# Performance work log

Hardware: AMD Instinct MI355X
Metric: run time of the kernel (lower is better)

Reference implementation:

```python
import math
import jax
import jax.numpy as jnp
from jax import lax

D_MODEL = 1024
BATCH = 2
SEQ = 8192
DEPTH = 4

GRID_W = 64
CTX_LEN = 256
D_MIX = D_MODEL
W_GROUP = D_MIX // 4
EPS = 1e-6
CONV_W = 3
ROPE_BASE = 10000.0

ML_HEADS = 4
ML_DH = W_GROUP // ML_HEADS
ML_CHUNK = 64

MLA_HEADS = 4
MLA_NOPE = 64
MLA_ROPE = 32
MLA_V = W_GROUP // MLA_HEADS
MLA_Q_LORA = 256
MLA_KV_LORA = 128
ATTN_BLOCK = 128

SSD_HEADDIM = 64
SSD_HEADS = W_GROUP // SSD_HEADDIM
SSD_GROUPS = 2
SSD_STATE = 128
SSD_CHUNK = 64

S5_GROUP = 16
S5_NGROUPS = W_GROUP // S5_GROUP
S5_STATE = 64

D_FF = 2816

ML_COLS = 4 * W_GROUP + 4 * ML_HEADS
MLA_COLS = MLA_Q_LORA + MLA_KV_LORA + MLA_ROPE
SSD_COLS = 2 * W_GROUP + 2 * SSD_GROUPS * SSD_STATE + 2 * SSD_HEADS
S5_COLS = W_GROUP
P_IN = ML_COLS + MLA_COLS + SSD_COLS + S5_COLS
SPLIT_IN = (ML_COLS, ML_COLS + MLA_COLS, ML_COLS + MLA_COLS + SSD_COLS)


def rmsnorm(x, g):
    x32 = x.astype(jnp.float32)
    y = x32 * lax.rsqrt(jnp.mean(x32 * x32, axis=-1, keepdims=True) + EPS)
    return (y * g.astype(jnp.float32)).astype(x.dtype)


def modulate(h, shift, scale):
    return h * (1 + scale) + shift


def dwconv(x, w, b=None):
    pad = (CONV_W - 1) // 2
    y = lax.conv_general_dilated(x, w[:, None, :].astype(x.dtype), window_strides=(1,),
                                 padding=((pad, pad),), dimension_numbers=('NWC', 'WIO', 'NWC'),
                                 feature_group_count=x.shape[-1])
    return y if b is None else y + b


def axial_rope_tables(n_tokens, dim):
    rows = n_tokens // GRID_W
    row = jnp.broadcast_to(jnp.arange(rows)[:, None], (rows, GRID_W)).reshape(-1).astype(jnp.float32)
    col = jnp.broadcast_to(jnp.arange(GRID_W)[None, :], (rows, GRID_W)).reshape(-1).astype(jnp.float32)
    n_freq = dim // 4
    inv = ROPE_BASE ** (-jnp.arange(n_freq, dtype=jnp.float32) / n_freq)
    ang = jnp.concatenate([row[:, None] * inv, col[:, None] * inv], axis=-1)
    return jnp.cos(ang), jnp.sin(ang)


def apply_rope(x, cos, sin):
    x1, x2 = jnp.split(x.astype(jnp.float32), 2, axis=-1)
    cs, sn = cos[:, None, :], sin[:, None, :]
    return jnp.concatenate([x1 * cs - x2 * sn, x1 * sn + x2 * cs], axis=-1).astype(x.dtype)


def mlstm_chunked(q, k, v, ig, lf, state):
    bsz, nh, T, dh = q.shape
    nc = T // ML_CHUNK

    def to_chunks(a):
        return jnp.moveaxis(a.reshape(a.shape[:2] + (nc, ML_CHUNK) + a.shape[3:]), 2, 0)

    mask = jnp.tril(jnp.ones((ML_CHUNK, ML_CHUNK), dtype=bool))

    def step(carry, blk):
        C, n, m = carry
        qb, kb, vb, ib, fb = blk
        b = jnp.cumsum(fb, axis=-1)
        dmat = jnp.where(mask, b[..., :, None] - b[..., None, :] + ib[..., None, :], -jnp.inf)
        inter = b + m[..., None]
        m_t = jnp.maximum(inter, jnp.max(dmat, axis=-1))
        w_inter = jnp.exp(inter - m_t)
        s = jnp.einsum('bhtd,bhsd->bhts', qb, kb) * jnp.exp(dmat - m_t[..., None])
        num = jnp.einsum('bhts,bhse->bhte', s, vb) + w_inter[..., None] * jnp.einsum('bhtd,bhde->bhte', qb, C)
        den = jnp.sum(s, axis=-1) + w_inter * jnp.einsum('bhtd,bhd->bht', qb, n)
        h = num / jnp.maximum(jnp.abs(den), jnp.exp(-m_t))[..., None]
        b_last = b[..., -1]
        w_log = b_last[..., None] - b + ib
        m_new = jnp.maximum(b_last + m, jnp.max(w_log, axis=-1))
        decay = jnp.exp(b_last + m - m_new)
        w_s = jnp.exp(w_log - m_new[..., None])
        C = decay[..., None, None] * C + jnp.einsum('bhs,bhsd,bhse->bhde', w_s, kb, vb)
        n = decay[..., None] * n + jnp.einsum('bhs,bhsd->bhd', w_s, kb)
        return (C, n, m_new), h

    state, h = lax.scan(step, state, tuple(to_chunks(a) for a in (q, k, v, ig, lf)))
    return jnp.moveaxis(h, 0, 2).reshape(bsz, nh, T, dh), state


def mlstm_mixer(pc, pl, gate_bias, norm_g):
    def prep(p):
        q, k, v, o, g = jnp.split(p, [W_GROUP, 2 * W_GROUP, 3 * W_GROUP, 4 * W_GROUP], axis=-1)
        bsz, T = p.shape[:2]

        def heads(a):
            return jnp.moveaxis(a.astype(jnp.float32).reshape(bsz, T, ML_HEADS, ML_DH), 2, 1)

        g = jnp.moveaxis(g.astype(jnp.float32).reshape(bsz, T, 4, ML_HEADS) + gate_bias, 1, 3)
        return heads(q), heads(k) * ML_DH ** -0.5, heads(v), o, g

    qc, kc, vc, oc, gc = prep(pc)
    ql, kl, vl, ol, gl = prep(pl)
    bsz = pl.shape[0]
    zero = (jnp.zeros((bsz, ML_HEADS, ML_DH, ML_DH), jnp.float32),
            jnp.zeros((bsz, ML_HEADS, ML_DH), jnp.float32),
            jnp.zeros((bsz, ML_HEADS), jnp.float32))
    flip = lambda a: jnp.flip(a, axis=2)
    hc_sum, hl_sum = 0.0, 0.0
    for d in range(2):
        ctx_args = (qc, kc, vc, gc[:, 2 * d], jax.nn.log_sigmoid(gc[:, 2 * d + 1]))
        lat_args = (ql, kl, vl, gl[:, 2 * d], jax.nn.log_sigmoid(gl[:, 2 * d + 1]))
        if d == 1:
            ctx_args = tuple(flip(a) for a in ctx_args)
            lat_args = tuple(flip(a) for a in lat_args)
        hc, st = mlstm_chunked(*ctx_args, zero)
        hl, _ = mlstm_chunked(*lat_args, st)
        if d == 1:
            hc, hl = flip(hc), flip(hl)
        hc_sum = hc_sum + hc
        hl_sum = hl_sum + hl

    def out(h, o):
        bsz_, _, T, _ = h.shape
        h = rmsnorm(jnp.moveaxis(h, 1, 2), norm_g.reshape(ML_HEADS, ML_DH)).reshape(bsz_, T, W_GROUP)
        return (h * jax.nn.sigmoid(o.astype(jnp.float32))).astype(o.dtype)

    return out(hc_sum, oc), out(hl_sum, ol)


def mla_mixer(pc, pl, q_norm, kv_norm, w_uq, w_ukv, cos, sin):
    scale = (MLA_NOPE + MLA_ROPE) ** -0.5

    def project(p, rotate):
        cq, ckv, kr = jnp.split(p, [MLA_Q_LORA, MLA_Q_LORA + MLA_KV_LORA], axis=-1)
        bsz, T = p.shape[:2]
        q = (rmsnorm(cq, q_norm) @ w_uq).reshape(bsz, T, MLA_HEADS, MLA_NOPE + MLA_ROPE)
        kv = (rmsnorm(ckv, kv_norm) @ w_ukv).reshape(bsz, T, MLA_HEADS, MLA_NOPE + MLA_V)
        q_nope, q_rope = jnp.split(q, [MLA_NOPE], axis=-1)
        k_nope, v = jnp.split(kv, [MLA_NOPE], axis=-1)
        kr = kr[:, :, None, :]
        if rotate:
            q_rope = apply_rope(q_rope, cos, sin)
            kr = apply_rope(kr, cos, sin)
        q = jnp.concatenate([q_nope, q_rope], axis=-1)
        k = jnp.concatenate([k_nope, jnp.broadcast_to(kr, k_nope.shape[:-1] + (MLA_ROPE,))], axis=-1)
        return q, k, v

    def attend(q, k, v):
        s = jnp.einsum('bqhd,bkhd->bhqk', q, k).astype(jnp.float32) * scale
        p = jax.nn.softmax(s, axis=-1).astype(v.dtype)
        return jnp.einsum('bhqk,bkhd->bqhd', p, v)

    qc, kc, vc = project(pc, False)
    ql, kl, vl = project(pl, True)
    bsz, Tc = pc.shape[:2]
    T = pl.shape[1]
    yc = attend(qc, kc, vc).reshape(bsz, Tc, W_GROUP)
    k_all = jnp.concatenate([kl, kc], axis=1)
    v_all = jnp.concatenate([vl, vc], axis=1)
    nb = T // ATTN_BLOCK
    qb = jnp.moveaxis(ql.reshape(bsz, nb, ATTN_BLOCK, MLA_HEADS, MLA_NOPE + MLA_ROPE), 1, 0)
    yl = lax.map(lambda qq: attend(qq, k_all, v_all), qb)
    yl = jnp.moveaxis(yl, 0, 1).reshape(bsz, T, W_GROUP)
    return yc, yl


def ssd_chunked(q, k, v, la, S):
    bsz, nh, T, _ = q.shape
    nc = T // SSD_CHUNK

    def to_chunks(a):
        return jnp.moveaxis(a.reshape(a.shape[:2] + (nc, SSD_CHUNK) + a.shape[3:]), 2, 0)

    mask = jnp.tril(jnp.ones((SSD_CHUNK, SSD_CHUNK), dtype=bool))

    def step(S, blk):
        qb, kb, vb, lb = blk
        cs = jnp.cumsum(lb, axis=-1)
        decay = jnp.exp(jnp.where(mask, cs[..., :, None] - cs[..., None, :], -jnp.inf))
        y = jnp.einsum('bhts,bhsp->bhtp', jnp.einsum('bhtn,bhsn->bhts', qb, kb) * decay, vb) \
            + jnp.exp(cs)[..., None] * jnp.einsum('bhtn,bhnp->bhtp', qb, S)
        w_s = jnp.exp(cs[..., -1:] - cs)
        S = jnp.exp(cs[..., -1])[..., None, None] * S + jnp.einsum('bhs,bhsn,bhsp->bhnp', w_s, kb, vb)
        return S, y

    S, y = lax.scan(step, S, tuple(to_chunks(a) for a in (q, k, v, la)))
    return jnp.moveaxis(y, 0, 2).reshape(bsz, nh, T, v.shape[-1]), S


def ssd_mixer(pc, pl, conv_w, conv_b, a_log, dt_bias, d_skip, norm_g):
    gn = SSD_GROUPS * SSD_STATE
    rep = SSD_HEADS // SSD_GROUPS

    def prep(p):
        z, xbc, dt = jnp.split(p, [W_GROUP, 2 * W_GROUP + 2 * gn], axis=-1)
        xbc = jax.nn.silu(dwconv(xbc, conv_w, conv_b)).astype(jnp.float32)
        xs, bm, cm = jnp.split(xbc, [W_GROUP, W_GROUP + gn], axis=-1)
        bsz, T = p.shape[:2]
        xs = jnp.moveaxis(xs.reshape(bsz, T, SSD_HEADS, SSD_HEADDIM), 2, 1)
        bm = jnp.repeat(jnp.moveaxis(bm.reshape(bsz, T, SSD_GROUPS, SSD_STATE), 2, 1), rep, axis=1)
        cm = jnp.repeat(jnp.moveaxis(cm.reshape(bsz, T, SSD_GROUPS, SSD_STATE), 2, 1), rep, axis=1)
        dt = jax.nn.softplus(dt.astype(jnp.float32).reshape(bsz, T, 2, SSD_HEADS) + dt_bias)
        return z, xs, bm, cm, jnp.moveaxis(dt, 1, 3)

    zc, xc, bc, cc, dtc = prep(pc)
    zl, xl, bl, cl, dtl = prep(pl)
    bsz = pl.shape[0]
    zero = jnp.zeros((bsz, SSD_HEADS, SSD_STATE, SSD_HEADDIM), jnp.float32)
    flip = lambda a: jnp.flip(a, axis=2)
    yc = d_skip[:, None, None] * xc
    yl = d_skip[:, None, None] * xl
    for d in range(2):
        A = -jnp.exp(a_log[d])[:, None]
        ctx_args = (cc, bc * dtc[:, d, ..., None], xc, dtc[:, d] * A)
        lat_args = (cl, bl * dtl[:, d, ..., None], xl, dtl[:, d] * A)
        if d == 1:
            ctx_args = tuple(flip(a) for a in ctx_args)
            lat_args = tuple(flip(a) for a in lat_args)
        hc, S = ssd_chunked(*ctx_args, zero)
        hl, _ = ssd_chunked(*lat_args, S)
        if d == 1:
            hc, hl = flip(hc), flip(hl)
        yc = yc + hc
        yl = yl + hl

    def out(y, z):
        bsz_, _, T, _ = y.shape
        y = jnp.moveaxis(y, 1, 2).reshape(bsz_, T, W_GROUP)
        return rmsnorm(y * jax.nn.silu(z.astype(jnp.float32)), norm_g).astype(z.dtype)

# ... rest of the reference not shown
```

## Files before the change

kernel.hip:

```cpp
#include <hip/hip_runtime.h>
#include <hip/hip_cooperative_groups.h>
#include <cstdio>
#include <cstdint>
namespace cg = cooperative_groups;

#ifndef PROBE_MASK
#define PROBE_MASK 63
#endif
#ifndef ZERO_FILL
#define ZERO_FILL 0
#endif
#ifndef MULTI_LAUNCH
#define MULTI_LAUNCH 0
#endif

typedef unsigned short bf16_t;
typedef short bf16x8 __attribute__((ext_vector_type(8)));
typedef float f32x4 __attribute__((ext_vector_type(4)));
typedef unsigned u32x4 __attribute__((ext_vector_type(4)));
typedef unsigned u32x2 __attribute__((ext_vector_type(2)));
#define DI __device__ __forceinline__
#define MFMA16(a, b, c) __builtin_amdgcn_mfma_f32_16x16x32_bf16((a), (b), (c), 0, 0, 0)

constexpr int NB = 2, T = 8192, TC = 256, NL = 4;
constexpr int NLAT = NB * T, NROW = NLAT + NB * TC;
constexpr int TALL = T + TC;
constexpr int PINP = 2816;
constexpr int C_MLQ = 0, C_MLK = 256, C_MLV = 512, C_MLO = 768, C_CQ = 1040, C_CKV = 1296, C_KR = 1424,
              C_Z = 1456, C_XBC = 1712, C_S5 = 2488;
constexpr int NCH = 132;
constexpr int DFF = 2816;

constexpr size_t SZ_WIN = (size_t)NL * 2816 * 1024 * 2, SZ_WUQ = (size_t)NL * 384 * 256 * 2, SZ_WUKV = (size_t)NL * 512 * 128 * 2,
                 SZ_WGLU = (size_t)NL * 256 * 256 * 2, SZ_WOUT = (size_t)NL * 1024 * 1024 * 2, SZ_WUP = (size_t)NL * 5632 * 1024 * 2,
                 SZ_WDN = (size_t)NL * 1024 * 2816 * 2, SZ_MOD = (size_t)NL * 3 * 6144 * 4, SZ_CTX = (size_t)512 * 1024 * 4,
                 SZ_HY = (size_t)NROW * 1024 * 2, SZ_GML = (size_t)NROW * 16 * 4, SZ_DTR = (size_t)NROW * 8 * 4, SZ_SSQ = (size_t)NROW * 4 * 4,
                 SZ_QRAW = (size_t)NROW * 384 * 2, SZ_KH = (size_t)NB * 4 * TALL * 64 * 2 + (size_t)NB * TALL * 32 * 2, SZ_VT = (size_t)NB * 4 * 64 * TALL * 2,
                 SZ_S5S = (size_t)NB * 16 * 2 * NCH * 128 * 4, SZ_MLM = (size_t)16 * NCH * 32 * 4, SZ_SSA = (size_t)16 * NCH * 32 * 4,
                 SZ_P = (size_t)NROW * PINP * 2, SZ_MLS = (size_t)16 * NCH * 4160 * 4, SZ_SSDS = (size_t)16 * NCH * 8192 * 4;
constexpr size_t OFF_WIN = 0, OFF_WUQ = OFF_WIN + SZ_WIN, OFF_WUKV = OFF_WUQ + SZ_WUQ, OFF_WGLU = OFF_WUKV + SZ_WUKV,
                 OFF_WOUT = OFF_WGLU + SZ_WGLU, OFF_WUP = OFF_WOUT + SZ_WOUT, OFF_WDN = OFF_WUP + SZ_WUP, OFF_MOD = OFF_WDN + SZ_WDN,
                 OFF_CTX = OFF_MOD + SZ_MOD, OFF_HY = OFF_CTX + SZ_CTX, OFF_GML = OFF_HY + SZ_HY, OFF_DTR = OFF_GML + SZ_GML,
                 OFF_SSQ = OFF_DTR + SZ_DTR, OFF_QRAW = OFF_SSQ + SZ_SSQ, OFF_KH = OFF_QRAW + SZ_QRAW, OFF_VT = OFF_KH + SZ_KH,
                 OFF_S5S = OFF_VT + SZ_VT, OFF_MLM = OFF_S5S + SZ_S5S, OFF_SSA = OFF_MLM + SZ_MLM,
                 OFF_R = ((OFF_SSA + SZ_SSA + 255) / 256) * 256, OFF_P = OFF_R, OFF_MLS = OFF_P + SZ_P, OFF_SSDS = OFF_MLS + SZ_MLS,
                 WS_NEED = OFF_SSDS + SZ_SSDS;
static_assert((size_t)NROW * 5632 * 2 <= SZ_P + SZ_MLS + SZ_SSDS, "UG overlay");

constexpr size_t OFF_KR = OFF_KH + (size_t)NB * 4 * TALL * 64 * 2;
struct Params {
  const float *x, *c, *ctx, *c_ctx, *w_mod, *b_mod, *norm1, *norm2, *w_in, *ml_gate_bias, *ml_norm, *mla_q_norm, *mla_kv_norm,
      *mla_w_uq, *mla_w_ukv, *ssd_conv_w, *ssd_conv_b, *ssd_a_log, *ssd_dt_bias, *ssd_d, *ssd_norm, *s5_a_re, *s5_a_im, *s5_log_dt,
      *s5_b_re, *s5_b_im, *s5_c_re, *s5_c_im, *s5_d, *s5_w_glu, *w_out, *ffn_w_up, *ffn_conv_w, *ffn_w_down, *final_norm;
  float* xb;
  char* ws;
  int ph_lo, ph_hi;
};

typedef __bf16 hbf16x2 __attribute__((ext_vector_type(2)));
typedef float f32x2 __attribute__((ext_vector_type(2)));
DI bf16_t f2bf(float x) { return __builtin_bit_cast(bf16_t, (__bf16)x); }
DI float bf2f(bf16_t v) { return __uint_as_float(((unsigned)v) << 16); }
DI unsigned pack2(float lo, float hi) { f32x2 v = {lo, hi}; return __builtin_bit_cast(unsigned, __builtin_convertvector(v, hbf16x2)); }
DI float bflo(unsigned w) { return __uint_as_float(w << 16); }
DI float bfhi(unsigned w) { return __uint_as_float(w & 0xffff0000u); }
DI float silu_f(float x) { return x / (1.f + __expf(-x)); }
DI float sigm_f(float x) { return 1.f / (1.f + __expf(-x)); }
DI float softplus_f(float x) { return fmaxf(x, 0.f) + log1pf(__expf(-fabsf(x))); }
DI float logsigm_f(float x) { return fminf(x, 0.f) - log1pf(__expf(-fabsf(x))); }
DI float gelu_tanh_f(float x) { float u = 0.7978845608f * (x + 0.044715f * x * x * x); return x * sigm_f(2.f * u); }
DI float wave_sum(float v) { for (int o = 32; o; o >>= 1) v += __shfl_xor(v, o); return v; }
DI float wave_max(float v) { for (int o = 32; o; o >>= 1) v = fmaxf(v, __shfl_xor(v, o)); return v; }
DI float wave_incl_scan(float v, int lane) { for (int o = 1; o < 64; o <<= 1) { float t = __shfl_up(v, o); if (lane >= o) v += t; } return v; }
DI float red16_max(float v) { v = fmaxf(v, __shfl_xor(v, 1)); v = fmaxf(v, __shfl_xor(v, 2)); v = fmaxf(v, __shfl_xor(v, 4)); v = fmaxf(v, __shfl_xor(v, 8)); return v; }
DI float red16_sum(float v) { v += __shfl_xor(v, 1); v += __shfl_xor(v, 2); v += __shfl_xor(v, 4); v += __shfl_xor(v, 8); return v; }
DI bf16x8 ld_frag(const bf16_t* p) { return *(const bf16x8*)p; }
DI bf16x8 mk_frag(unsigned a, unsigned b, unsigned c, unsigned d) { u32x4 u = {a, b, c, d}; return __builtin_bit_cast(bf16x8, u); }
DI bf16x8 frag_from_f32(const float* p, float sgn) {
  float4 a = *(const float4*)p, b = *(const float4*)(p + 4);
  return mk_frag(pack2(a.x * sgn, a.y * sgn), pack2(a.z * sgn, a.w * sgn), pack2(b.x * sgn, b.y * sgn), pack2(b.z * sgn, b.w * sgn));
}
DI int ltid() { int t = threadIdx.x; asm volatile("" : "+v"(t)); return t; }
DI int row_of(int b, int part, int t) { return part ? NLAT + b * TC + t : b * T + t; }

DI void tr_tile(const float* __restrict__ src, int K, int N, bf16_t* __restrict__ dst, const float* gain, int glo, int ghi, int tk, int tn, float* tile) {
  const int tid = ltid(), c4 = tid & 15, rq = tid >> 4;
  const bool vec = (N & 3) == 0;
#pragma unroll
  for (int rr = 0; rr < 4; ++rr) {
    const int r = rr * 16 + rq, k = tk * 64 + r, n = tn * 64 + c4 * 4;
    float4 v;
    if (vec && n + 3 < N) v = *(const float4*)(src + (size_t)k * N + n);
    else { v.x = n < N ? src[(size_t)k * N + n] : 0.f; v.y = n + 1 < N ? src[(size_t)k * N + n + 1] : 0.f; v.z = n + 2 < N ? src[(size_t)k * N + n + 2] : 0.f; v.w = n + 3 < N ? src[(size_t)k * N + n + 3] : 0.f; }
    if (gain && k >= glo && k < ghi) { const float g = gain[k - glo]; v.x *= g; v.y *= g; v.z *= g; v.w *= g; }
    *(float4*)(tile + r * 68 + c4 * 4) = v;
  }
  __syncthreads();
#pragma unroll
  for (int q = 0; q < 2; ++q) {
    const int id = tid + 256 * q, n = id >> 3, k0 = (id & 7) * 8;
    u32x4 o;
    o.x = pack2(tile[(k0 + 0) * 68 + n], tile[(k0 + 1) * 68 + n]); o.y = pack2(tile[(k0 + 2) * 68 + n], tile[(k0 + 3) * 68 + n]);
    o.z = pack2(tile[(k0 + 4) * 68 + n], tile[(k0 + 5) * 68 + n]); o.w = pack2(tile[(k0 + 6) * 68 + n], tile[(k0 + 7) * 68 + n]);
    *(u32x4*)(dst + (size_t)(tn * 64 + n) * K + tk * 64 + k0) = o;
  }
  __syncthreads();
}

constexpr int TR_PER_LAYER = 3128, P0_TR = NL * TR_PER_LAYER, P0_MOD = NL * 96, P0_CPX = NLAT * 1024 / 4096, P0_CPC = 512 * 1024 / 4096;
constexpr int P0_ZERO = (int)((WS_NEED - OFF_HY + 65535) / 65536);
constexpr int P0_ITEMS = P0_TR + P0_MOD + P0_CPX + P0_CPC + (ZERO_FILL ? P0_ZERO : 0);

DI void p0_item(const Params& p, int item, char* smem) {
  const int tid = ltid();
  if (item < P0_MOD) {
    const int l = item / 96, cb = item % 96, cl = tid & 63, kq = tid >> 6;
    float* sv = (float*)smem;
    float* red = sv + 3072;
    for (int i = tid; i < 1024; i += 256) { sv[i] = silu_f(p.c[i]); sv[1024 + i] = silu_f(p.c[1024 + i]); sv[2048 + i] = silu_f(p.c_ctx[i]); }
    __syncthreads();
    const int col = cb * 64 + cl; const float* W = p.w_mod + (size_t)l * 1024 * 6144 + col;
    float a0 = 0.f, a1 = 0.f, a2 = 0.f;
#pragma unroll 16
    for (int k = kq * 256; k < kq * 256 + 256; ++k) { const float w = W[(size_t)k * 6144]; a0 += sv[k] * w; a1 += sv[1024 + k] * w; a2 += sv[2048 + k] * w; }
    red[(kq * 3 + 0) * 64 + cl] = a0; red[(kq * 3 + 1) * 64 + cl] = a1; red[(kq * 3 + 2) * 64 + cl] = a2;
    __syncthreads();
    if (tid < 192) {
      const int s = tid >> 6; const float bm = p.b_mod[l * 6144 + col];
      const float v = red[(0 * 3 + s) * 64 + cl] + red[(1 * 3 + s) * 64 + cl] + red[(2 * 3 + s) * 64 + cl] + red[(3 * 3 + s) * 64 + cl] + bm;
      ((float*)(p.ws + OFF_MOD))[(size_t)(l * 3 + s) * 6144 + col] = v;
    }
    __syncthreads();
// ... 682 lines not shown
    for (int ns = 0; ns < 4; ++ns) {
      f32x4 a = {0.f, 0.f, 0.f, 0.f}, bq = {0.f, 0.f, 0.f, 0.f};
#pragma unroll
      for (int ks = 0; ks < 2; ++ks) a = MFMA16(ld_frag(Sb + (16 * w + l15) * 72 + ks * 32 + g4 * 8), ld_frag(Xt + (16 * ns + l15) * 72 + ks * 32 + g4 * 8), a);
#pragma unroll
      for (int ks = 0; ks < 4; ++ks) bq = MFMA16(ld_frag(Cm + (16 * w + l15) * 136 + ks * 32 + g4 * 8), frag_from_f32(St + (16 * ns + l15) * 128 + ks * 32 + g4 * 8, 1.f), bq);
#pragma unroll
      for (int j = 0; j < 4; ++j) ys[ns][j] += a[j] + __expf(ci[j]) * bq[j];
    }
  }
  bf16_t* Y = (bf16_t*)(p.ws + OFF_HY); float* SSQ = (float*)(p.ws + OFF_SSQ);
  const float dsk = p.ssd_d[l * 4 + h];
#pragma unroll
  for (int j = 0; j < 4; ++j) {
    const int i = 16 * w + 4 * g4 + j, row = row0 + i; float ss = 0.f;
#pragma unroll
    for (int ns = 0; ns < 4; ++ns) {
      const int pp = 16 * ns + l15;
      const float xv = bf2f(Xt[pp * 72 + i]);
      const float z = bf2f(P[(size_t)row * PINP + C_Z + h * 64 + pp]);
      const float g = (ys[ns][j] + dsk * xv) * silu_f(z);
      ss += g * g; Y[(size_t)row * 1024 + 512 + h * 64 + pp] = f2bf(g);
    }
    ss = red16_sum(ss);
    if (l15 == 0) SSQ[(size_t)h * NROW + row] = ss;
  }
  __syncthreads();
}

struct S5Par { float are, aim, bre[16], bim[16]; };
DI void s5_params(const Params& p, int l, int dir, int g, int n, S5Par& q, float& dtv, float& lre, float& lim) {
  const int ai = ((l * 2 + dir) * 16 + g) * 64 + n;
  lre = fminf(p.s5_a_re[ai], -1e-4f); lim = p.s5_a_im[ai];
  dtv = __expf(p.s5_log_dt[(l * 2 + dir) * 16 + g]);
  const float mag = __expf(lre * dtv), ang = lim * dtv;
  q.are = mag * cosf(ang); q.aim = mag * sinf(ang);
  const float den = lre * lre + lim * lim;
  const float fre = ((q.are - 1.f) * lre + q.aim * lim) / den, fim = (q.aim * lre - (q.are - 1.f) * lim) / den;
  const float* br = p.s5_b_re + ((size_t)(l * 16 + g) * 64 + n) * 16; const float* bi = p.s5_b_im + ((size_t)(l * 16 + g) * 64 + n) * 16;
#pragma unroll
  for (int j = 0; j < 16; ++j) { q.bre[j] = fre * br[j] - fim * bi[j]; q.bim[j] = fre * bi[j] + fim * br[j]; }
}
DI void s5_step(const S5Par& q, const bf16_t* us, int s, float& xr, float& xi) {
  const u32x4 a0 = *(const u32x4*)(us + s * 16), a1 = *(const u32x4*)(us + s * 16 + 8);
  const unsigned uw[8] = {a0.x, a0.y, a0.z, a0.w, a1.x, a1.y, a1.z, a1.w};
  float br = 0.f, bi = 0.f;
#pragma unroll
  for (int j = 0; j < 8; ++j) { const float a = bflo(uw[j]), c = bfhi(uw[j]); br += q.bre[2 * j] * a + q.bre[2 * j + 1] * c; bi += q.bim[2 * j] * a + q.bim[2 * j + 1] * c; }
  const float nr = q.are * xr - q.aim * xi + br, ni = q.are * xi + q.aim * xr + bi;
  xr = nr; xi = ni;
}
DI void s5_p1(const Params& p, int l, int item, char* smem) {
  const int lane = ltid() & 63, wi = item * 4 + __builtin_amdgcn_readfirstlane(ltid() >> 6);
  const int tcg = wi % NCH; int r = wi / NCH; const int dir = r & 1; r >>= 1; const int g = r & 15, b = r >> 4;
  int part, tc, row0; chunk_geom(tcg, b, part, tc, row0);
  const int c = chain_slot(dir, part, tc);
  S5Par q; float dtv, lre, lim; s5_params(p, l, dir, g, lane, q, dtv, lre, lim);
  const bf16_t* up = (const bf16_t*)(p.ws + OFF_P) + (size_t)(row0 + lane) * PINP + C_S5 + g * 16;
  bf16_t* us = (bf16_t*)smem + __builtin_amdgcn_readfirstlane(ltid() >> 6) * 1024;
  *(u32x4*)(us + lane * 16) = *(const u32x4*)up; *(u32x4*)(us + lane * 16 + 8) = *(const u32x4*)(up + 8);
  float xr = 0.f, xi = 0.f;
  for (int st = 0; st < 64; ++st) { const int s = dir ? 63 - st : st; s5_step(q, us, s, xr, xi); }
  float* S = (float*)(p.ws + OFF_S5S) + ((size_t)((b * 16 + g) * 2 + dir) * NCH + c) * 128;
  S[lane] = xr; S[64 + lane] = xi;
}
DI void s5_p2(const Params& p, int l, int item) {
  const int gi = item * 256 + ltid(), n = gi & 63, dir = (gi >> 6) & 1, g = (gi >> 7) & 15, b = gi >> 11;
  const int ai = ((l * 2 + dir) * 16 + g) * 64 + n;
  const float lre = fminf(p.s5_a_re[ai], -1e-4f), lim = p.s5_a_im[ai], dtv = __expf(p.s5_log_dt[(l * 2 + dir) * 16 + g]);
  const float mag = __expf(64.f * lre * dtv), ang = 64.f * (lim * dtv);
  const float ar = mag * cosf(ang), aim = mag * sinf(ang);
  float* S = (float*)(p.ws + OFF_S5S) + (size_t)((b * 16 + g) * 2 + dir) * NCH * 128 + n;
  float xr = 0.f, xi = 0.f;
  for (int c0 = 0; c0 < NCH; c0 += 12) {
    float dr[12], di[12];
#pragma unroll
    for (int i = 0; i < 12; ++i) { dr[i] = S[(c0 + i) * 128]; di[i] = S[(c0 + i) * 128 + 64]; }
#pragma unroll
    for (int i = 0; i < 12; ++i) { S[(c0 + i) * 128] = xr; S[(c0 + i) * 128 + 64] = xi; const float nr = ar * xr - aim * xi + dr[i], ni = ar * xi + aim * xr + di[i]; xr = nr; xi = ni; }
  }
}
DI void s5_p3(const Params& p, int l, int item, char* smem) {
  const int tid = ltid(), lane = tid & 63, w = __builtin_amdgcn_readfirstlane(tid >> 6), l15 = lane & 15, g4 = lane >> 4;
  const int tcg = item % NCH, b = item / NCH;
  int part, tc, row0; chunk_geom(tcg, b, part, tc, row0);
  bf16_t* xs = (bf16_t*)smem + w * (16 * 136);
  bf16_t* yg = (bf16_t*)smem + 4 * 16 * 136;
  const bf16_t* P = (const bf16_t*)(p.ws + OFF_P);
#pragma unroll 1
  for (int gi = 0; gi < 4; ++gi) {
    const int g = w + 4 * gi;
    const bf16_t* up = P + (size_t)(row0 + lane) * PINP + C_S5 + g * 16;
    bf16_t* us = (bf16_t*)smem + 25600 + w * 1024;
    *(u32x4*)(us + lane * 16) = *(const u32x4*)up; *(u32x4*)(us + lane * 16 + 8) = *(const u32x4*)(up + 8);
    f32x4 yt[4];
#pragma unroll
    for (int ib = 0; ib < 4; ++ib) yt[ib] = (f32x4){0.f, 0.f, 0.f, 0.f};
#pragma unroll
    for (int dir = 0; dir < 2; ++dir) {
      S5Par q; float dtv, lre, lim; s5_params(p, l, dir, g, lane, q, dtv, lre, lim);
      const int c = chain_slot(dir, part, tc);
      const float* S = (const float*)(p.ws + OFF_S5S) + ((size_t)((b * 16 + g) * 2 + dir) * NCH + c) * 128;
      float xr = S[lane], xi = S[64 + lane];
      bf16x8 cf[4];
#pragma unroll
      for (int ks = 0; ks < 4; ++ks) {
        const int k = ks * 32 + g4 * 8;
        const float* src = (k < 64 ? p.s5_c_re : p.s5_c_im) + ((size_t)(l * 16 + g) * 16 + l15) * 64 + (k & 63);
        cf[ks] = frag_from_f32(src, k < 64 ? 1.f : -1.f);
      }
#pragma unroll
      for (int blk = 0; blk < 4; ++blk) {
        asm volatile("s_waitcnt lgkmcnt(0)" ::: "memory");
#pragma unroll 4
        for (int st = 0; st < 16; ++st) {
          const int step = blk * 16 + st, s = dir ? 63 - step : step;
          s5_step(q, us, s, xr, xi);
          xs[(s & 15) * 136 + lane] = f2bf(xr); xs[(s & 15) * 136 + 64 + lane] = f2bf(xi);
        }
        asm volatile("s_waitcnt lgkmcnt(0)" ::: "memory");
        f32x4 a = {0.f, 0.f, 0.f, 0.f};
#pragma unroll
        for (int ks = 0; ks < 4; ++ks) a = MFMA16(ld_frag(xs + l15 * 136 + ks * 32 + g4 * 8), cf[ks], a);
        const int ib = dir ? 3 - blk : blk;
        yt[ib] += a;
      }
    }
#pragma unroll
    for (int ib = 0; ib < 4; ++ib)
#pragma unroll
      for (int j = 0; j < 4; ++j) {
        const int tok = 16 * ib + 4 * g4 + j, ch = g * 16 + l15;
        const float u = bf2f(P[(size_t)(row0 + tok) * PINP + C_S5 + ch]);
        yg[tok * 264 + ch] = f2bf(gelu_tanh_f(yt[ib][j] + p.s5_d[l * 256 + ch] * u));
      }
  }
  __syncthreads();
  const bf16_t* Wg = (const bf16_t*)(p.ws + OFF_WGLU) + (size_t)l * 256 * 256;
  bf16_t* Y = (bf16_t*)(p.ws + OFF_HY);
#pragma unroll 1
  for (int ns = 0; ns < 4; ++ns) {
    f32x4 acc[4];
#pragma unroll
    for (int ms = 0; ms < 4; ++ms) acc[ms] = (f32x4){0.f, 0.f, 0.f, 0.f};
#pragma unroll
    for (int ks = 0; ks < 8; ++ks) {
      const bf16x8 wf = ld_frag(Wg + (size_t)(64 * w + 16 * ns + l15) * 256 + ks * 32 + g4 * 8);
#pragma unroll
      for (int ms = 0; ms < 4; ++ms) acc[ms] = MFMA16(wf, ld_frag(yg + (16 * ms + l15) * 264 + ks * 32 + g4 * 8), acc[ms]);
    }
#pragma unroll
    for (int ms = 0; ms < 4; ++ms) {
      const int tok = 16 * ms + l15, n0 = 64 * w + 16 * ns + 4 * g4;
      const u32x2 yv = *(const u32x2*)(yg + tok * 264 + n0);
      f32x4 o; o[0] = bflo(yv.x) * sigm_f(acc[ms][0]); o[1] = bfhi(yv.x) * sigm_f(acc[ms][1]); o[2] = bflo(yv.y) * sigm_f(acc[ms][2]); o[3] = bfhi(yv.y) * sigm_f(acc[ms][3]);
      store_bf4(Y + (size_t)(row0 + tok) * 1024 + 768 + n0, o);
    }
  }
  __syncthreads();
}

DI void outproj_item(const Params& p, int l, int item, char* smem) {
  const int mt = item >> 3, nt = item & 7;
  const float* MOD = (const float*)(p.ws + OFF_MOD);
  gemm_tile<1, 2>((const bf16_t*)(p.ws + OFF_HY), 1024, (const bf16_t*)(p.ws + OFF_WOUT) + (size_t)l * 1024 * 1024, 1024, 1024, mt * 128, nt * 128, smem, (const float*)(p.ws + OFF_SSQ),
               [&](int row, int col, f32x4 v) {
                 const int s = row < NLAT ? row / T : 2;
                 const f32x4 gt = *(const f32x4*)(MOD + (size_t)(l * 3 + s) * 6144 + 2048 + col);
                 float* xp = row < NLAT ? p.xb + (size_t)row * 1024 + col : (float*)(p.ws + OFF_CTX) + (size_t)(row - NLAT) * 1024 + col;
                 *(f32x4*)xp = *(f32x4*)xp + gt * v;
               });
}
DI void ffnup_item(const Params& p, int l, int item, char* smem) {
  const int mt = item / 44, nt = item % 44;
  bf16_t* UG = (bf16_t*)(p.ws + OFF_R);
  bf16_t* Ts = (bf16_t*)smem;
  const int m0 = mt * 128, n0 = nt * 128;
  gemm_tile<0, 0>((const bf16_t*)(p.ws + OFF_HY), 1024, (const bf16_t*)(p.ws + OFF_WUP) + (size_t)l * 5632 * 1024, 1024, 1024, mt * 128, nt * 128, smem, nullptr,
               [&](int row, int col, f32x4 v) { store_bf4(Ts + (row - m0) * 136 + (col - n0), v); });
  __syncthreads();
  { const int tid = ltid();
#pragma unroll
    for (int i = 0; i < 8; ++i) { const int id = tid + 256 * i, r = id >> 4, c = id & 15; *(u32x4*)(UG + (size_t)(m0 + r) * 5632 + n0 + c * 8) = *(const u32x4*)(Ts + r * 136 + c * 8); } }
  __syncthreads();
}
DI void act_item(const Params& p, int l, int item) {
  bf16_t* UG = (bf16_t*)(p.ws + OFF_R);
  const float* cw = p.ffn_conv_w + (size_t)l * 3 * DFF;
  for (int i = 0; i < 11; ++i) {
    const int id = ltid() + 256 * i, r = id / 352, cc = id % 352, row = item * 8 + r, k = cc * 8;
    int t, tl; if (row < NLAT) { t = row % T; tl = T; } else { t = (row - NLAT) % TC; tl = TC; }
    bf16_t* up = UG + (size_t)row * 5632 + k; const bf16_t* gp = up + DFF;
    const u32x4 z = {0u, 0u, 0u, 0u};
    const u32x4 u = *(const u32x4*)up, g0 = *(const u32x4*)gp, gm = t > 0 ? *(const u32x4*)(gp - 5632) : z, gn = t < tl - 1 ? *(const u32x4*)(gp + 5632) : z;
    const float uf[8] = {bflo(u.x), bfhi(u.x), bflo(u.y), bfhi(u.y), bflo(u.z), bfhi(u.z), bflo(u.w), bfhi(u.w)};
    const float a[8] = {bflo(gm.x), bfhi(gm.x), bflo(gm.y), bfhi(gm.y), bflo(gm.z), bfhi(gm.z), bflo(gm.w), bfhi(gm.w)};
    const float m[8] = {bflo(g0.x), bfhi(g0.x), bflo(g0.y), bfhi(g0.y), bflo(g0.z), bfhi(g0.z), bflo(g0.w), bfhi(g0.w)};
    const float n[8] = {bflo(gn.x), bfhi(gn.x), bflo(gn.y), bfhi(gn.y), bflo(gn.z), bfhi(gn.z), bflo(gn.w), bfhi(gn.w)};
    float o[8];
#pragma unroll
    for (int j = 0; j < 8; ++j) o[j] = silu_f(cw[k + j] * a[j] + cw[DFF + k + j] * m[j] + cw[2 * DFF + k + j] * n[j]) * uf[j];
    u32x4 ov; ov.x = pack2(o[0], o[1]); ov.y = pack2(o[2], o[3]); ov.z = pack2(o[4], o[5]); ov.w = pack2(o[6], o[7]);
    *(u32x4*)up = ov;
  }
}
DI void ffndown_item(const Params& p, int l, int item, char* smem) {
  const int mt = item >> 3, nt = item & 7;
  const float* MOD = (const float*)(p.ws + OFF_MOD);
  gemm_tile<0, 2>((const bf16_t*)(p.ws + OFF_R), 5632, (const bf16_t*)(p.ws + OFF_WDN) + (size_t)l * 1024 * 2816, 2816, 2816, mt * 128, nt * 128, smem, nullptr,
               [&](int row, int col, f32x4 v) {
                 const int s = row < NLAT ? row / T : 2;
                 const f32x4 gt = *(const f32x4*)(MOD + (size_t)(l * 3 + s) * 6144 + 5120 + col);
                 float* xp = row < NLAT ? p.xb + (size_t)row * 1024 + col : (float*)(p.ws + OFF_CTX) + (size_t)(row - NLAT) * 1024 + col;
                 *(f32x4*)xp = *(f32x4*)xp + gt * v;
               });
}
DI void final_item(const Params& p, int item) {
  const int lane = ltid() & 63, w = __builtin_amdgcn_readfirstlane(ltid() >> 6), row = item * 4 + w;
  float* x = p.xb + (size_t)row * 1024;
  float4 v[4]; float ss = 0.f;
#pragma unroll
  for (int i = 0; i < 4; ++i) { v[i] = *(const float4*)(x + (i * 64 + lane) * 4); ss += v[i].x * v[i].x + v[i].y * v[i].y + v[i].z * v[i].z + v[i].w * v[i].w; }
  ss = wave_sum(ss);
  const float rstd = rsqrtf(ss * (1.f / 1024.f) + 1e-6f);
#pragma unroll
  for (int i = 0; i < 4; ++i) {
    const int k = (i * 64 + lane) * 4; const float4 g = *(const float4*)(p.final_norm + k);
    float4 o; o.x = v[i].x * rstd * g.x; o.y = v[i].y * rstd * g.y; o.z = v[i].z * rstd * g.z; o.w = v[i].w * rstd * g.w;
    *(float4*)(x + k) = o;
  }
}

constexpr int PPL = 12;
constexpr int N_PHASES = 2 + NL * PPL;
#define FOR_ITEMS(n) for (int it = blockIdx.x; it < (n); it += gridDim.x)

DI void run_phase(const Params& p, int ph, char* smem) {
  if (ph == 0) { FOR_ITEMS(P0_ITEMS) p0_item(p, it, smem); return; }
  if (ph == N_PHASES - 1) { FOR_ITEMS(NLAT / 4) final_item(p, it); return; }
  const int l = (ph - 1) / PPL, k = (ph - 1) % PPL;
  const int mtiles = (l == NL - 1) ? 128 : 132;
  switch (k) {
    case 0: FOR_ITEMS(NROW / 4) norm_item(p, l, 0, it); break;
    case 1: FOR_ITEMS(132 * 22) gemm_in_item(p, l, it, smem); break;
    case 2: FOR_ITEMS(2112) s5_p1(p, l, it, smem); break;
    case 3: {
      constexpr int n0 = 2112, n1 = n0 + 2112, n2 = n1 + 528, n3 = n2 + 396, n5 = n3 + 66;
      FOR_ITEMS(n5) {
        if (it < n0) ssd_p1(p, l, it, smem);
        else if (it < n1) mlstm_p1(p, l, it - n0, smem);
        else if (it < n2) kvproj_item(p, l, it - n1, smem);
        else if (it < n3) qproj_item(p, l, it - n2, smem);
        else ropek_item(p, it - n3);
      }
    } break;
    case 4: {
      constexpr int n0 = 512, n1 = n0 + 260, n2 = n1 + 16;
      FOR_ITEMS(n2) { if (it < n0) ssd_p2(p, it); else if (it < n1) mlstm_p2(p, it - n0); else s5_p2(p, l, it - n1); }
    } break;
    case 5: FOR_ITEMS(264) s5_p3(p, l, it, smem); break;
    case 6: {
      constexpr int n0 = 528, n2 = n0 + 1056, n3 = n2 + 1056;
      const bool late = blockIdx.x >= (gridDim.x >> 1);
      if (!late) { FOR_ITEMS(n0) attn_item(p, it, smem); }
      FOR_ITEMS(n3) {
        if (it < n0) continue;
        if (it < n2) ssd_p3(p, l, it - n0, smem);
        else mlstm_p3(p, l, it - n2, smem);
      }
      if (late) { FOR_ITEMS(n0) attn_item(p, it, smem); }
    } break;
    case 7: FOR_ITEMS(mtiles * 8) outproj_item(p, l, it, smem); break;
    case 8: FOR_ITEMS(mtiles * 32) norm_item(p, l, 1, it); break;
    case 9: FOR_ITEMS(mtiles * 44) ffnup_item(p, l, it, smem); break;
    case 10: FOR_ITEMS(mtiles * 16) act_item(p, l, it); break;
    case 11: FOR_ITEMS(mtiles * 8) ffndown_item(p, l, it, smem); break;
  }
}

#ifndef HASH_LO
#define HASH_LO OFF_MOD
#define HASH_HI WS_NEED
#endif
#ifndef PROBE_N
#define PROBE_N 0
#endif
DI void hash_dump(const Params& p) {
  const size_t NOUT = (size_t)NLAT * 1024, nw = (HASH_HI - HASH_LO) / 4;
  const unsigned* wsw = (const unsigned*)(p.ws + HASH_LO);
  for (size_t i = (size_t)blockIdx.x * 256 + threadIdx.x; i < NOUT; i += (size_t)gridDim.x * 256) {
    unsigned h = 12345u;
    for (size_t j = i; j < nw; j += NOUT) h = h * 1664525u + wsw[j];
    p.xb[i] = (float)(h & 0xFFFFFFu);
  }
}

#define XB_TMO      128
#define XB_XCNT(j)  (256  + 64 * (j))
#define XB_XSUB(j)  (1280 + 64 * (j))
#define XB_XGEN(j)  (2304 + 64 * (j))
#define XB_TOP      3328
#define XB_TOPGEN   3392
#define XCD_BAR_WORDS 3456
#define XB_SPIN_CAP (1u << 22)
#define LAS __attribute__((address_space(3)))
DI unsigned xb_ld(unsigned* p) { return __hip_atomic_load(p, __ATOMIC_RELAXED, __HIP_MEMORY_SCOPE_AGENT); }
DI unsigned xb_add(unsigned* p, unsigned v) { return __hip_atomic_fetch_add(p, v, __ATOMIC_RELAXED, __HIP_MEMORY_SCOPE_AGENT); }
DI unsigned xb_xcc_id() { return (unsigned)__builtin_amdgcn_s_getreg((3 << 11) | 20) & 0xFu; }
#define XB_SPIN(cond, bar) do { unsigned _sp = 0; while (cond) { __builtin_amdgcn_s_sleep(1); \
    if ((++_sp & 255u) == 0u) { if (xb_ld(&(bar)[XB_TMO])) break; if (_sp > XB_SPIN_CAP) { atomicAdd(&(bar)[XB_TMO], 1u); break; } } } } while (0)
struct XcdBarrier { unsigned* bar; unsigned x; volatile LAS unsigned* st; };
DI XcdBarrier xcd_barrier_post(unsigned* bar, volatile LAS unsigned* st) {
  XcdBarrier b; b.bar = bar; b.x = xb_xcc_id(); b.st = st;
  if (threadIdx.x == 0) (void)xb_add(&bar[XB_XCNT(b.x)], 1u);
  return b;
}
DI void xcd_barrier_complete(unsigned* bar, unsigned x, unsigned& nloc, unsigned& nx) {
  const unsigned G = gridDim.x;
  unsigned sum, cnt, mine, sp = 0u;
  for (;;) {
    sum = 0u; cnt = 0u; mine = 0u;
#pragma unroll
    for (unsigned j = 0; j < 16; ++j) { const unsigned c = xb_ld(&bar[XB_XCNT(j)]); sum += c; cnt += (c > 0u) ? 1u : 0u; mine = (j == x) ? c : mine; }
    if (sum == G) break;
    __builtin_amdgcn_s_sleep(1);
    if ((++sp & 255u) == 0u) { if (xb_ld(&bar[XB_TMO])) break; if (sp > XB_SPIN_CAP) { atomicAdd(&bar[XB_TMO], 1u); break; } }
  }
  nloc = mine > 0u ? mine : 1u; nx = cnt > 0u ? cnt : 1u;
}
DI void xcd_barrier(const XcdBarrier& b) {
  asm volatile("s_waitcnt vmcnt(0)" ::: "memory");
  __syncthreads();
  if (threadIdx.x == 0) {
    unsigned* bar = b.bar;
    __builtin_amdgcn_s_waitcnt(0);
    unsigned nloc = b.st[0], nx = b.st[1];
    if (nloc == 0u) { xcd_barrier_complete(bar, b.x, nloc, nx); b.st[0] = nloc; b.st[1] = nx; }
    const unsigned old = xb_add(&bar[XB_XSUB(b.x)], 1u);
    const unsigned gen = old / nloc;
    if (old + 1u == (gen + 1u) * nloc) {
      __builtin_amdgcn_fence(__ATOMIC_RELEASE, "agent");
      asm volatile("s_waitcnt vmcnt(0)" ::: "memory");
      const unsigned og = xb_add(&bar[XB_TOP], 1u);
      const unsigned tg = og / nx;
      if (og + 1u == (tg + 1u) * nx) xb_add(&bar[XB_TOPGEN], 1u);
      else XB_SPIN(xb_ld(&bar[XB_TOPGEN]) == tg, bar);
      __builtin_amdgcn_fence(__ATOMIC_ACQUIRE, "agent");
      xb_add(&bar[XB_XGEN(b.x)], 1u);
      asm volatile("s_waitcnt vmcnt(0)" ::: "memory");
    } else {
      XB_SPIN(xb_ld(&bar[XB_XGEN(b.x)]) == gen, bar);
      __builtin_amdgcn_fence(__ATOMIC_ACQUIRE, "agent");
      asm volatile("s_waitcnt vmcnt(0)" ::: "memory");
    }
  }
  __syncthreads();
}
constexpr size_t OFF_BAR = ((WS_NEED + 255) / 256) * 256;
constexpr int SMEM_BYTES = 59392;
__global__ void __launch_bounds__(256, 2) trunk_fwd(Params p) {
  __shared__ __attribute__((aligned(16))) char smem[SMEM_BYTES];
  __shared__ uint4 xb_words;
  cg::grid_group grid = cg::this_grid();
  if (threadIdx.x == 0) xb_words = make_uint4(0u, 0u, 0u, 0u);
  __syncthreads();
  XcdBarrier xb = xcd_barrier_post((unsigned*)(p.ws + OFF_BAR), (volatile LAS unsigned*)&xb_words);
  for (int ph = p.ph_lo; ph < p.ph_hi; ++ph) {
    run_phase(p, ph, smem);
    if (ph + 1 < p.ph_hi) { if (ph == p.ph_lo) grid.sync(); else xcd_barrier(xb); }
  }
}

__global__ void __launch_bounds__(256) hash_kernel(Params p) { hash_dump(p); }

extern "C" void kernel_launch(void* const* d_in, const int* in_sizes, int n_in, void* d_out, int out_size, void* d_ws, size_t ws_size, hipStream_t stream) {
  static int grid_blocks = 0;
  if (!grid_blocks) {
    int dev = 0, cus = 0, per_cu = 0;
    hipGetDevice(&dev);
    hipDeviceGetAttribute(&cus, hipDeviceAttributeMultiprocessorCount, dev);
    hipOccupancyMaxActiveBlocksPerMultiprocessor(&per_cu, trunk_fwd, 256, 0);
    if (per_cu > 2) per_cu = 2;
    grid_blocks = cus * per_cu;
  }
  if (ws_size < OFF_BAR + XCD_BAR_WORDS * 4) { fprintf(stderr, "workspace too small: %zu < %zu\n", ws_size, (size_t)WS_NEED); return; }
  Params p{};
  const float** fp = (const float**)&p;
  for (int i = 0; i < 35; ++i) fp[i] = (const float*)d_in[i];
  p.xb = (float*)d_out; p.ws = (char*)d_ws;
#if MULTI_LAUNCH
#if PROBE_N
  for (int ph = 0; ph < PROBE_N; ++ph) { p.ph_lo = ph; p.ph_hi = ph + 1; hipLaunchKernelGGL(trunk_fwd, dim3(grid_blocks), dim3(256), 0, stream, p); }
  hipLaunchKernelGGL(hash_kernel, dim3(grid_blocks), dim3(256), 0, stream, p);
#else
  for (int ph = 0; ph < N_PHASES; ++ph) { p.ph_lo = ph; p.ph_hi = ph + 1; hipLaunchKernelGGL(trunk_fwd, dim3(grid_blocks), dim3(256), 0, stream, p); }
#endif
#else
  p.ph_lo = 0; p.ph_hi = N_PHASES;
  hipMemsetAsync((char*)d_ws + OFF_BAR, 0, XCD_BAR_WORDS * 4, stream);
  void* args[] = {&p};
  hipError_t e = hipLaunchCooperativeKernel((void*)trunk_fwd, dim3(grid_blocks), dim3(256), args, 0, stream);
  if (e != hipSuccess) fprintf(stderr, "cooperative launch failed: %s (grid %d)\n", hipGetErrorString(e), grid_blocks);
#endif
}
```

Before: 7.220 ms.

## Reschedule S5 phases to drop one grid barrier per layer and split GLU

Moves the S5 cross-chunk scan (s5_p2) into the earlier projection phase, and runs s5_p3 alongside the SSD/mLSTM second passes. The fused GLU GEMM is split out of s5_p3 into separate tiled glu_item work that runs in the attention/p3 phase, with the intermediate written to a new global workspace buffer. s5_p3 is halved into two items per chunk to improve load balance. This removes one grid-wide barrier per layer (PPL 12 to 11) and reduces serialization, at the cost of extra global memory traffic for the GLU intermediate.

```diff
diff --git a/kernel.hip b/kernel.hip
--- a/kernel.hip
+++ b/kernel.hip
@@ -48,6 +48,8 @@
 static_assert((size_t)NROW * 5632 * 2 <= SZ_P + SZ_MLS + SZ_SSDS, "UG overlay");
 
 constexpr size_t OFF_KR = OFF_KH + (size_t)NB * 4 * TALL * 64 * 2;
+constexpr size_t OFF_YG = ((WS_NEED + 255) / 256) * 256;
+constexpr size_t OFF_BAR = OFF_YG + (size_t)NROW * 256 * 2;
 struct Params {
   const float *x, *c, *ctx, *c_ctx, *w_mod, *b_mod, *norm1, *norm2, *w_in, *ml_gate_bias, *ml_norm, *mla_q_norm, *mla_kv_norm,
       *mla_w_uq, *mla_w_ukv, *ssd_conv_w, *ssd_conv_b, *ssd_a_log, *ssd_dt_bias, *ssd_d, *ssd_norm, *s5_a_re, *s5_a_im, *s5_log_dt,
@@ -896,14 +898,14 @@
 }
 DI void s5_p3(const Params& p, int l, int item, char* smem) {
   const int tid = ltid(), lane = tid & 63, w = __builtin_amdgcn_readfirstlane(tid >> 6), l15 = lane & 15, g4 = lane >> 4;
-  const int tcg = item % NCH, b = item / NCH;
+  const int half = item & 1; const int r2 = item >> 1; const int tcg = r2 % NCH, b = r2 / NCH;
   int part, tc, row0; chunk_geom(tcg, b, part, tc, row0);
   bf16_t* xs = (bf16_t*)smem + w * (16 * 136);
-  bf16_t* yg = (bf16_t*)smem + 4 * 16 * 136;
+  bf16_t* YG = (bf16_t*)(p.ws + OFF_YG);
   const bf16_t* P = (const bf16_t*)(p.ws + OFF_P);
 #pragma unroll 1
-  for (int gi = 0; gi < 4; ++gi) {
-    const int g = w + 4 * gi;
+  for (int gi = 0; gi < 2; ++gi) {
+    const int g = half * 8 + w + 4 * gi;
     const bf16_t* up = P + (size_t)(row0 + lane) * PINP + C_S5 + g * 16;
     bf16_t* us = (bf16_t*)smem + 25600 + w * 1024;
     *(u32x4*)(us + lane * 16) = *(const u32x4*)up; *(u32x4*)(us + lane * 16 + 8) = *(const u32x4*)(up + 8);
@@ -946,32 +948,20 @@
       for (int j = 0; j < 4; ++j) {
         const int tok = 16 * ib + 4 * g4 + j, ch = g * 16 + l15;
         const float u = bf2f(P[(size_t)(row0 + tok) * PINP + C_S5 + ch]);
-        yg[tok * 264 + ch] = f2bf(gelu_tanh_f(yt[ib][j] + p.s5_d[l * 256 + ch] * u));
+        YG[(size_t)(row0 + tok) * 256 + ch] = f2bf(gelu_tanh_f(yt[ib][j] + p.s5_d[l * 256 + ch] * u));
       }
   }
   __syncthreads();
-  const bf16_t* Wg = (const bf16_t*)(p.ws + OFF_WGLU) + (size_t)l * 256 * 256;
-  bf16_t* Y = (bf16_t*)(p.ws + OFF_HY);
-#pragma unroll 1
-  for (int ns = 0; ns < 4; ++ns) {
-    f32x4 acc[4];
-#pragma unroll
-    for (int ms = 0; ms < 4; ++ms) acc[ms] = (f32x4){0.f, 0.f, 0.f, 0.f};
-#pragma unroll
-    for (int ks = 0; ks < 8; ++ks) {
-      const bf16x8 wf = ld_frag(Wg + (size_t)(64 * w + 16 * ns + l15) * 256 + ks * 32 + g4 * 8);
-#pragma unroll
-      for (int ms = 0; ms < 4; ++ms) acc[ms] = MFMA16(wf, ld_frag(yg + (16 * ms + l15) * 264 + ks * 32 + g4 * 8), acc[ms]);
-    }
-#pragma unroll
-    for (int ms = 0; ms < 4; ++ms) {
-      const int tok = 16 * ms + l15, n0 = 64 * w + 16 * ns + 4 * g4;
-      const u32x2 yv = *(const u32x2*)(yg + tok * 264 + n0);
-      f32x4 o; o[0] = bflo(yv.x) * sigm_f(acc[ms][0]); o[1] = bfhi(yv.x) * sigm_f(acc[ms][1]); o[2] = bflo(yv.y) * sigm_f(acc[ms][2]); o[3] = bfhi(yv.y) * sigm_f(acc[ms][3]);
-      store_bf4(Y + (size_t)(row0 + tok) * 1024 + 768 + n0, o);
-    }
-  }
-  __syncthreads();
+}
+DI void glu_item(const Params& p, int l, int item, char* smem) {
+  const int mt = item >> 1, nt = item & 1;
+  const bf16_t* YG = (const bf16_t*)(p.ws + OFF_YG); bf16_t* Y = (bf16_t*)(p.ws + OFF_HY);
+  gemm_tile<0, 0>(YG, 256, (const bf16_t*)(p.ws + OFF_WGLU) + (size_t)l * 256 * 256, 256, 256, mt * 128, nt * 128, smem, nullptr,
+                  [&](int row, int col, f32x4 v) {
+                    const u32x2 yv = *(const u32x2*)(YG + (size_t)row * 256 + col);
+                    f32x4 o; o[0] = bflo(yv.x) * sigm_f(v[0]); o[1] = bfhi(yv.x) * sigm_f(v[1]); o[2] = bflo(yv.y) * sigm_f(v[2]); o[3] = bfhi(yv.y) * sigm_f(v[3]);
+                    store_bf4(Y + (size_t)row * 1024 + 768 + col, o);
+                  });
 }
 
 DI void outproj_item(const Params& p, int l, int item, char* smem) {
@@ -1045,7 +1035,7 @@
   }
 }
 
-constexpr int PPL = 12;
+constexpr int PPL = 11;
 constexpr int N_PHASES = 2 + NL * PPL;
 #define FOR_ITEMS(n) for (int it = blockIdx.x; it < (n); it += gridDim.x)
 
@@ -1060,35 +1050,36 @@
     case 2: FOR_ITEMS(2112) s5_p1(p, l, it, smem); break;
     case 3: {
       constexpr int n0 = 2112, n1 = n0 + 2112, n2 = n1 + 528, n3 = n2 + 396, n5 = n3 + 66;
-      FOR_ITEMS(n5) {
+      FOR_ITEMS(n5 + 16) {
         if (it < n0) ssd_p1(p, l, it, smem);
         else if (it < n1) mlstm_p1(p, l, it - n0, smem);
         else if (it < n2) kvproj_item(p, l, it - n1, smem);
         else if (it < n3) qproj_item(p, l, it - n2, smem);
-        else ropek_item(p, it - n3);
+        else if (it < n5) ropek_item(p, it - n3);
+        else s5_p2(p, l, it - n5);
       }
     } break;
     case 4: {
-      constexpr int n0 = 512, n1 = n0 + 260, n2 = n1 + 16;
-      FOR_ITEMS(n2) { if (it < n0) ssd_p2(p, it); else if (it < n1) mlstm_p2(p, it - n0); else s5_p2(p, l, it - n1); }
+      constexpr int n0 = 528, n1 = n0 + 512, n2 = n1 + 260;
+      FOR_ITEMS(n2) { if (it < n0) s5_p3(p, l, it, smem); else if (it < n1) ssd_p2(p, it - n0); else mlstm_p2(p, it - n1); }
     } break;
-    case 5: FOR_ITEMS(264) s5_p3(p, l, it, smem); break;
-    case 6: {
-      constexpr int n0 = 528, n2 = n0 + 1056, n3 = n2 + 1056;
+    case 5: {
+      constexpr int n0 = 528, n2 = n0 + 1056, n3x = n2 + 1056, n3 = n3x + 264;
       const bool late = blockIdx.x >= (gridDim.x >> 1);
       if (!late) { FOR_ITEMS(n0) attn_item(p, it, smem); }
       FOR_ITEMS(n3) {
         if (it < n0) continue;
         if (it < n2) ssd_p3(p, l, it - n0, smem);
-        else mlstm_p3(p, l, it - n2, smem);
+        else if (it < n3x) mlstm_p3(p, l, it - n2, smem);
+        else glu_item(p, l, it - n3x, smem);
       }
       if (late) { FOR_ITEMS(n0) attn_item(p, it, smem); }
     } break;
-    case 7: FOR_ITEMS(mtiles * 8) outproj_item(p, l, it, smem); break;
-    case 8: FOR_ITEMS(mtiles * 32) norm_item(p, l, 1, it); break;
-    case 9: FOR_ITEMS(mtiles * 44) ffnup_item(p, l, it, smem); break;
-    case 10: FOR_ITEMS(mtiles * 16) act_item(p, l, it); break;
-    case 11: FOR_ITEMS(mtiles * 8) ffndown_item(p, l, it, smem); break;
+    case 6: FOR_ITEMS(mtiles * 8) outproj_item(p, l, it, smem); break;
+    case 7: FOR_ITEMS(mtiles * 32) norm_item(p, l, 1, it); break;
+    case 8: FOR_ITEMS(mtiles * 44) ffnup_item(p, l, it, smem); break;
+    case 9: FOR_ITEMS(mtiles * 16) act_item(p, l, it); break;
+    case 10: FOR_ITEMS(mtiles * 8) ffndown_item(p, l, it, smem); break;
   }
 }
 
@@ -1170,7 +1161,6 @@
   }
   __syncthreads();
 }
-constexpr size_t OFF_BAR = ((WS_NEED + 255) / 256) * 256;
 constexpr int SMEM_BYTES = 59392;
 __global__ void __launch_bounds__(256, 2) trunk_fwd(Params p) {
   __shared__ __attribute__((aligned(16))) char smem[SMEM_BYTES];
```

Result: faster. 7.020 ms (-2.8%).
